# Kernel tuning notes

Hardware: AMD Instinct MI355X
Metric: run time of the kernel (lower is better)

Reference implementation:

```python
"""Hybrid streaming-encoder trunk: 4 interleaved layers (Mamba-2 SSD / short gated conv),
each followed by a gated ConvFFN, all with sandwich RMSNorm.

Input  x: (BATCH, SEQ, D_MODEL) float32.
Output  : (BATCH, SEQ, D_MODEL) float32.
Layer i uses token mixer (i mod 2): 0 -> Mamba-2 SSD, 1 -> short gated convolution.
All mixers are causal in time (causal convs, forward recurrence), hence chunk-causal.
"""
import jax, jax.numpy as jnp
from jax import lax
import numpy as np

D_MODEL = 1024
BATCH = 4
SEQ = 4096
DEPTH = 4

CHUNK = 64
N_MIXERS = 2
EPS = 1e-6

SSD_EXPAND = 2
SSD_D_INNER = SSD_EXPAND * D_MODEL
SSD_HEAD_DIM = 64
SSD_N_HEADS = SSD_D_INNER // SSD_HEAD_DIM
SSD_N_GROUPS = 8
SSD_D_STATE = 128
SSD_CONV_W = 4
SSD_BC_DIM = SSD_N_GROUPS * SSD_D_STATE
SSD_CONV_DIM = SSD_D_INNER + 2 * SSD_BC_DIM
SSD_IN_DIM = SSD_D_INNER + SSD_CONV_DIM + SSD_N_HEADS

SC_WIDTH = D_MODEL
SC_CONV_W = 3

FFN_HIDDEN = 2816
FFN_CONV_W = 3

N_SSD_LAYERS = (DEPTH + 1) // 2
N_SC_LAYERS = DEPTH // 2


def rms_norm(x, g):
    xf = x.astype(jnp.float32)
    y = xf * lax.rsqrt(jnp.mean(xf * xf, axis=-1, keepdims=True) + EPS)
    return (y * g.astype(jnp.float32)).astype(x.dtype)


def causal_dwconv(x, w, b=None):
    """Depthwise causal conv over positions. x: (B, L, C), w: (K, C), b: (C,)."""
    k = w.shape[0]
    length = x.shape[1]
    xp = jnp.pad(x, ((0, 0), (k - 1, 0), (0, 0)))
    out = xp[:, 0:length] * w[0]
    for t in range(1, k):
        out = out + xp[:, t:t + length] * w[t]
    if b is not None:
        out = out + b
    return out


def ssd_scan(x, dt, a_head, b_in, c_in):
    """Chunked SSD. x: (b,l,h,p), dt: (b,l,h) f32, a_head: (h,) negative,
    b_in/c_in: (b,l,g,n). Returns y: (b,l,h,p) float32."""
    bsz, length, h, p = x.shape
    g, n = b_in.shape[2], b_in.shape[3]
    r = h // g
    nc = length // CHUNK
    xf = (x.astype(jnp.float32) * dt[..., None]).reshape(bsz, nc, CHUNK, g, r, p)
    a = (dt * a_head).reshape(bsz, nc, CHUNK, g, r)
    a = jnp.moveaxis(a, 2, -1)
    a_cs = jnp.cumsum(a, axis=-1)
    bc = b_in.astype(jnp.float32).reshape(bsz, nc, CHUNK, g, n)
    cc = c_in.astype(jnp.float32).reshape(bsz, nc, CHUNK, g, n)
    seg = a_cs[..., :, None] - a_cs[..., None, :]
    tri = jnp.tril(jnp.ones((CHUNK, CHUNK), dtype=bool))
    lmat = jnp.exp(jnp.where(tri, seg, -jnp.inf))
    cb = jnp.einsum("bclgn,bcsgn->bcgls", cc, bc)
    y_diag = jnp.einsum("bcgls,bcgrls,bcsgrp->bclgrp", cb, lmat, xf)
    decay_states = jnp.exp(a_cs[..., -1:] - a_cs)
    states = jnp.einsum("bclgn,bcgrl,bclgrp->bcgrpn", bc, decay_states, xf)
    chunk_decay = jnp.exp(a_cs[..., -1])

    def step(s, inp):
        st, dec = inp
        return s * dec[..., None, None] + st, s

    init = jnp.zeros((bsz, g, r, p, n), jnp.float32)
    _, prev = lax.scan(step, init, (jnp.moveaxis(states, 1, 0), jnp.moveaxis(chunk_decay, 1, 0)))
    prev = jnp.moveaxis(prev, 0, 1)
    y_off = jnp.einsum("bclgn,bcgrpn,bcgrl->bclgrp", cc, prev, jnp.exp(a_cs))
    return (y_diag + y_off).reshape(bsz, length, h, p)


def ssd_mixer(h, w_in, conv_w, conv_b, dt_bias, a_log, d_skip, norm_w, w_out):
    bsz, length, _ = h.shape
    zxbcdt = h @ w_in
    z = zxbcdt[..., :SSD_D_INNER]
    xbc = zxbcdt[..., SSD_D_INNER:SSD_D_INNER + SSD_CONV_DIM]
    dt_raw = zxbcdt[..., SSD_D_INNER + SSD_CONV_DIM:]
    xbc = jax.nn.silu(causal_dwconv(xbc, conv_w, conv_b))
    xs = xbc[..., :SSD_D_INNER].reshape(bsz, length, SSD_N_HEADS, SSD_HEAD_DIM)
    bs = xbc[..., SSD_D_INNER:SSD_D_INNER + SSD_BC_DIM].reshape(bsz, length, SSD_N_GROUPS, SSD_D_STATE)
    cs = xbc[..., SSD_D_INNER + SSD_BC_DIM:].reshape(bsz, length, SSD_N_GROUPS, SSD_D_STATE)
    dt = jax.nn.softplus(dt_raw.astype(jnp.float32) + dt_bias.astype(jnp.float32))
    a_head = -jnp.exp(a_log.astype(jnp.float32))
    y = ssd_scan(xs, dt, a_head, bs, cs)
    y = y + xs.astype(jnp.float32) * d_skip.astype(jnp.float32)[:, None]
    y = y.reshape(bsz, length, SSD_D_INNER).astype(h.dtype)
    y = rms_norm(y * jax.nn.silu(z), norm_w)
    return y @ w_out


def shortconv_mixer(h, w_in, conv_w, w_out):
    bcv = h @ w_in
    gb = bcv[..., :SC_WIDTH]
    gc = bcv[..., SC_WIDTH:2 * SC_WIDTH]
    v = bcv[..., 2 * SC_WIDTH:]
    u = causal_dwconv(gc * v, conv_w)
    return (gb * u) @ w_out


def conv_ffn(h, w_up, conv_w, conv_b, w_down):
    up = h @ w_up
    gate = causal_dwconv(up[..., :FFN_HIDDEN], conv_w, conv_b)
    val = up[..., FFN_HIDDEN:]
    return (jax.nn.silu(gate) * val) @ w_down


def setup_inputs(seed: int = 0) -> dict:
    key = jax.random.key(seed)
    ks = jax.random.split(key, 20)
    f32 = jnp.float32
    nrm = lambda k, shape, s: jax.random.normal(k, shape, f32) * s
    x = jax.random.normal(ks[0], (BATCH, SEQ, D_MODEL), f32)
    gains = lambda k: 1.0 + nrm(k, (DEPTH, D_MODEL), 0.02)
    dt0 = jnp.exp(jax.random.uniform(ks[8], (N_SSD_LAYERS, SSD_N_HEADS), f32,
                                     np.float32(np.log(1e-3)), np.float32(np.log(1e-1))))
    return {
        "x": x,
        "mix_pre_g": gains(ks[1]),
        "mix_post_g": gains(ks[2]),
        "ffn_pre_g": gains(ks[3]),
        "ffn_post_g": gains(ks[4]),
        "ssd_w_in": nrm(ks[5], (N_SSD_LAYERS, D_MODEL, SSD_IN_DIM), D_MODEL ** -0.5),
        "ssd_conv_w": nrm(ks[6], (N_SSD_LAYERS, SSD_CONV_W, SSD_CONV_DIM), SSD_CONV_W ** -0.5),
        "ssd_conv_b": nrm(ks[7], (N_SSD_LAYERS, SSD_CONV_DIM), 0.01),
        "ssd_dt_bias": dt0 + jnp.log(-jnp.expm1(-dt0)),
        "ssd_A_log": jnp.log(jax.random.uniform(ks[9], (N_SSD_LAYERS, SSD_N_HEADS), f32, 1.0, 16.0)),
        "ssd_D": 1.0 + nrm(ks[10], (N_SSD_LAYERS, SSD_N_HEADS), 0.1),
        "ssd_norm_w": 1.0 + nrm(ks[11], (N_SSD_LAYERS, SSD_D_INNER), 0.02),
        "ssd_w_out": nrm(ks[12], (N_SSD_LAYERS, SSD_D_INNER, D_MODEL), SSD_D_INNER ** -0.5),
        "sc_w_in": nrm(ks[13], (N_SC_LAYERS, D_MODEL, 3 * SC_WIDTH), D_MODEL ** -0.5),
        "sc_conv_w": nrm(ks[14], (N_SC_LAYERS, SC_CONV_W, SC_WIDTH), SC_CONV_W ** -0.5),
        "sc_w_out": nrm(ks[15], (N_SC_LAYERS, SC_WIDTH, D_MODEL), SC_WIDTH ** -0.5),
        "ffn_w_up": nrm(ks[16], (DEPTH, D_MODEL, 2 * FFN_HIDDEN), D_MODEL ** -0.5),
        "ffn_conv_w": nrm(ks[17], (DEPTH, FFN_CONV_W, FFN_HIDDEN), FFN_CONV_W ** -0.5),
        "ffn_conv_b": nrm(ks[18], (DEPTH, FFN_HIDDEN), 0.01),
        "ffn_w_down": nrm(ks[19], (DEPTH, FFN_HIDDEN, D_MODEL), FFN_HIDDEN ** -0.5),
    }


def reference(x, mix_pre_g, mix_post_g, ffn_pre_g, ffn_post_g,
              ssd_w_in, ssd_conv_w, ssd_conv_b, ssd_dt_bias, ssd_A_log, ssd_D,
              ssd_norm_w, ssd_w_out, sc_w_in, sc_conv_w, sc_w_out,
              ffn_w_up, ffn_conv_w, ffn_conv_b, ffn_w_down):
    for i in range(DEPTH):
        j = i // N_MIXERS
        h = rms_norm(x, mix_pre_g[i])
        if i % N_MIXERS == 0:
            m = ssd_mixer(h, ssd_w_in[j], ssd_conv_w[j], ssd_conv_b[j], ssd_dt_bias[j],
                          ssd_A_log[j], ssd_D[j], ssd_norm_w[j], ssd_w_out[j])
        else:
            m = shortconv_mixer(h, sc_w_in[j], sc_conv_w[j], sc_w_out[j])
        x = x + rms_norm(m, mix_post_g[i])
        f = conv_ffn(rms_norm(x, ffn_pre_g[i]), ffn_w_up[i], ffn_conv_w[i], ffn_conv_b[i], ffn_w_down[i])
        x = x + rms_norm(f, ffn_post_g[i])
    return x
```

## Files before the change

### kernel.hip

```cpp
#include <hip/hip_runtime.h>
#include <hip/hip_cooperative_groups.h>
#include <cstdio>
#include <cstdint>
namespace cg = cooperative_groups;

#ifndef ONE_LAUNCH
#define ONE_LAUNCH 1
#endif
#ifndef FAST_SSD
#define FAST_SSD 1
#endif
#ifndef PROBE
#define PROBE 0
#endif
#ifndef HIDE_CONV
#define HIDE_CONV 0
#endif
#ifndef FUSE_RESID
#define FUSE_RESID 1
#endif
#ifndef FAST_GEMM
#define FAST_GEMM 1
#endif

// ... 37 lines not shown
constexpr size_t WS_SSQY = WS_SSQP + (size_t)M_ * 16 * 4;
constexpr size_t WS_BAR = WS_SSQY + (size_t)2 * M_ * 8;
constexpr size_t WS_CNT = WS_BAR + 16384;
constexpr size_t WS_XCH = WS_CNT + 16384;
constexpr size_t WS_END = WS_XCH + (size_t)64 * 4 * 256 * 4;
constexpr float SSQ_FIX = 16777216.f, SSQ_UNFIX = 1.0f / 16777216.f;
static_assert(WS_END <= 369098752ull, "workspace budget");

#if HIDE_CONV
constexpr unsigned CONV_PREP_MASK = 0x0001u;
#else
constexpr unsigned CONV_PREP_MASK = 0xFFFFu;
#endif
struct Args { const float* in[20]; float* out; unsigned char* ws; int ph_lo, ph_hi; };

__device__ __forceinline__ unsigned pk2(float lo, float hi) { unsigned r; asm volatile("v_cvt_pk_bf16_f32 %0, %1, %2" : "=v"(r) : "v"(lo), "v"(hi)); return r; }
__device__ __forceinline__ float bf_lo(unsigned w) { return __uint_as_float(w << 16); }
__device__ __forceinline__ float bf_hi(unsigned w) { return __uint_as_float(w & 0xffff0000u); }
__device__ __forceinline__ float bf2f(bf16_t h) { return __uint_as_float(((unsigned)h) << 16); }
__device__ __forceinline__ void unpack8(const uint4 v, float* f) {
    f[0] = bf_lo(v.x); f[1] = bf_hi(v.x); f[2] = bf_lo(v.y); f[3] = bf_hi(v.y); f[4] = bf_lo(v.z); f[5] = bf_hi(v.z); f[6] = bf_lo(v.w); f[7] = bf_hi(v.w);
}
__device__ __forceinline__ uint4 pack8(const float* f) { uint4 o; o.x = pk2(f[0], f[1]); o.y = pk2(f[2], f[3]); o.z = pk2(f[4], f[5]); o.w = pk2(f[6], f[7]); return o; }
__device__ __forceinline__ float silu_f(float x) { return x * __builtin_amdgcn_rcpf(1.0f + __expf(-x)); }
__device__ __forceinline__ float softplus_f(float x) { return x > 20.f ? x : log1pf(__expf(x)); }
__device__ __forceinline__ int opaque_tid() { int t = threadIdx.x; asm volatile("" : "+v"(t)); return t; }
__device__ __forceinline__ float rsx(const float* ssqx, int row) { const f32x4 p = *(const f32x4*)(ssqx + (size_t)row * 4); return rsqrtf(((p[0] + p[1]) + (p[2] + p[3])) * (1.0f / 1024.f) + EPS_); }
__device__ __forceinline__ float wave_sum(float v) {
#pragma unroll
    for (int o = 1; o < 64; o <<= 1) v += __shfl_xor(v, o);
    return v;
}


struct RsCache { LAS float* tab; int pm; };
__device__ __forceinline__ void rs_cache_fill(RsCache& C, const float* ssqx, int pm, int wr, int lane) {
    if (C.pm != pm) {
        C.tab[lane] = rsx(ssqx, pm * 256 + wr * 64 + lane); C.tab[64 + lane] = rsx(ssqx, pm * 256 + 128 + wr * 64 + lane);
        C.pm = pm;
    }
}

#define XB_TMO      128
#define XB_XCNT(j)  (256  + 64 * (j))
#define XB_XSUB(j)  (1280 + 64 * (j))
#define XB_XGEN(j)  (2304 + 64 * (j))
#define XB_TOP      3328
#define XB_TOPGEN   3392
#define XCD_BAR_WORDS 3456
#define XB_SPIN_CAP (1u << 20)
__device__ __forceinline__ unsigned xb_ld(unsigned* p)              { return __hip_atomic_load(p, __ATOMIC_RELAXED, __HIP_MEMORY_SCOPE_AGENT); }
__device__ __forceinline__ unsigned xb_add(unsigned* p, unsigned v) { return __hip_atomic_fetch_add(p, v, __ATOMIC_RELAXED, __HIP_MEMORY_SCOPE_AGENT); }
__device__ __forceinline__ unsigned xb_xcc_id() { return (unsigned)__builtin_amdgcn_s_getreg((3 << 11) | 20) & 0xFu; }
#define XB_SPIN(cond, bar) do { unsigned _sp = 0; while (cond) { \
    if ((++_sp & 255u) == 0u) { if (xb_ld(&(bar)[XB_TMO])) break; if (_sp > XB_SPIN_CAP) { atomicAdd(&(bar)[XB_TMO], 1u); break; } } } } while (0)
struct XcdBarrier { unsigned* bar; unsigned x; volatile LAS unsigned* st; };
__device__ __forceinline__ XcdBarrier xcd_barrier_post(unsigned* bar, volatile LAS unsigned* st) {
    XcdBarrier b; b.bar = bar; b.x = xb_xcc_id(); b.st = st;
    if (threadIdx.x == 0) (void)xb_add(&bar[XB_XCNT(b.x)], 1u);
    return b;
}
__device__ __forceinline__ void xcd_barrier_complete(unsigned* bar, unsigned x, unsigned& nloc, unsigned& nx) {
    const unsigned G = gridDim.x * gridDim.y * gridDim.z;
    unsigned sum, cnt, mine, sp = 0u;
    for (;;) {
        sum = 0u; cnt = 0u; mine = 0u;
#pragma unroll
        for (unsigned jx = 0; jx < 16; ++jx) { const unsigned c = xb_ld(&bar[XB_XCNT(jx)]); sum += c; cnt += (c > 0u) ? 1u : 0u; mine = (jx == x) ? c : mine; }
        if (sum == G) break;
        __builtin_amdgcn_s_sleep(1);
        if ((++sp & 255u) == 0u) { if (xb_ld(&bar[XB_TMO])) break; if (sp > XB_SPIN_CAP) { atomicAdd(&bar[XB_TMO], 1u); break; } }
    }
    nloc = mine > 0u ? mine : 1u; nx = cnt > 0u ? cnt : 1u;
}
__device__ __forceinline__ void xcd_barrier(const XcdBarrier& b) {
    asm volatile("s_waitcnt vmcnt(0)" ::: "memory");
    __syncthreads();
    if (threadIdx.x == 0) {
        unsigned* bar = b.bar;
        __builtin_amdgcn_s_waitcnt(0);
        unsigned nloc = b.st[0], nx = b.st[1];
        if (nloc == 0u) { xcd_barrier_complete(bar, b.x, nloc, nx); b.st[0] = nloc; b.st[1] = nx; }
        const unsigned old = xb_add(&bar[XB_XSUB(b.x)], 1u);
        const unsigned gen = old / nloc;
        if (old + 1u == (gen + 1u) * nloc) {
            __builtin_amdgcn_fence(__ATOMIC_RELEASE, "agent");
            asm volatile("s_waitcnt vmcnt(0)" ::: "memory");
            const unsigned og = xb_add(&bar[XB_TOP], 1u);
            const unsigned tg = og / nx;
            if (og + 1u == (tg + 1u) * nx) xb_add(&bar[XB_TOPGEN], 1u);
            else XB_SPIN(xb_ld(&bar[XB_TOPGEN]) == tg, bar);
            __builtin_amdgcn_fence(__ATOMIC_ACQUIRE, "agent");
            xb_add(&bar[XB_XGEN(b.x)], 1u);
            asm volatile("s_waitcnt vmcnt(0)" ::: "memory");
        } else {
            XB_SPIN(xb_ld(&bar[XB_XGEN(b.x)]) == gen, bar);
            __builtin_amdgcn_fence(__ATOMIC_ACQUIRE, "agent");
            asm volatile("s_waitcnt vmcnt(0)" ::: "memory");
        }
    }
    __syncthreads();
}

namespace pg8 {
constexpr int BM = 256, BK = 64, HALF = 128, HTB = HALF * BK * 2, STAGE_BYTES = 8 * HTB, NXCD = 8, WGM = 8;
__host__ __device__ __forceinline__ int lds_byte(int r, int c) { const int st = (r >> 4) * 2 + (c >> 5), rr = r & 15, cc = c & 31, ob = rr * 64 + cc * 2; return st * 1024 + (ob ^ (((ob >> 9) & 1) << 5)); }
__host__ __device__ __forceinline__ void stage_rc(int b, int& R, int& C) { const int st = b / 1024, sb = b % 1024, swz = sb ^ (((sb >> 9) & 1) << 5); R = (st >> 1) * 16 + swz / 64; C = (st & 1) * 32 + (swz % 64) / 2; }
// ... 347 lines not shown
                }
                q += __shfl_xor(q, 16); q += __shfl_xor(q, 32);
                if (fq == 0) P[rl * 4 + wc] = q;
            }
            asm volatile("" ::: "memory");
        }
        asm volatile("s_waitcnt lgkmcnt(0)" ::: "memory"); __builtin_amdgcn_s_barrier(); asm volatile("" ::: "memory");
        if (tid < 256 && !outf) { const f32x4 p = *(const LAS f32x4*)(P + tid * 4); ssqx[(size_t)(u.pm * 256 + tid) * 4 + u.pn] = (p[0] + p[1]) + (p[2] + p[3]); }
    }
};

template <int CTRL> __device__ __forceinline__ float dppz(float x) { return __builtin_bit_cast(float, __builtin_amdgcn_update_dpp(0, __builtin_bit_cast(int, x), CTRL, 0xf, 0xf, true)); }
struct EpiFfnUp {
    static constexpr bool AFTER_DRAIN = false;
    bf16_t* act; const float* rs; const float* cw; const float* cb; bf16_t* sideg; bf16_t* sidev;
    __device__ __forceinline__ void fast(const f32x4 (&acc)[2][2][4][2], const pg8::Unit& u, int wr, int wc, int fr, int fq, RsCache& rsc) const {
        asm volatile("" : "+v"(fr), "+v"(fq));
        rs_cache_fill(rsc, rs, u.pm, wr, fq * 16 + fr);
        typedef float f32x2 __attribute__((ext_vector_type(2)));
        const int ch = u.pn * 128 + wc * 32 + 8 * fq;
        f32x2 w0[4], w1[4], w2[4], bb[4];
#pragma unroll
        for (int h = 0; h < 2; ++h) { const f32x4 t0 = *(const f32x4*)(cw + ch + 4 * h), t1 = *(const f32x4*)(cw + FH + ch + 4 * h), t2 = *(const f32x4*)(cw + 2 * FH + ch + 4 * h), t3 = *(const f32x4*)(cb + ch + 4 * h);
            w0[2 * h] = (f32x2){t0[0], t0[1]}; w0[2 * h + 1] = (f32x2){t0[2], t0[3]}; w1[2 * h] = (f32x2){t1[0], t1[1]}; w1[2 * h + 1] = (f32x2){t1[2], t1[3]};
            w2[2 * h] = (f32x2){t2[0], t2[1]}; w2[2 * h + 1] = (f32x2){t2[2], t2[3]}; bb[2 * h] = (f32x2){t3[0], t3[1]}; bb[2 * h + 1] = (f32x2){t3[2], t3[3]}; }
#pragma unroll
        for (int ai = 0; ai < 2; ++ai) {
            const int rowb = u.pm * 256 + ai * 128 + wr * 64, blk = rowb >> 6;
            f32x2 gp[4];
#pragma unroll
            for (int m = 0; m < 4; ++m) {
                const int row = rowb + m * 16 + fr; const float s = rsc.tab[ai * 64 + m * 16 + fr]; const f32x2 s2 = (f32x2){s, s};
                f32x2 g[4], o[4], v[4];
#pragma unroll
                for (int cp = 0; cp < 4; ++cp) { const int n = cp >> 1, e0 = (cp & 1) * 2;
                    g[cp] = (f32x2){acc[ai][0][m][n][e0], acc[ai][0][m][n][e0 + 1]} * s2; v[cp] = (f32x2){acc[ai][1][m][n][e0], acc[ai][1][m][n][e0 + 1]} * s2; }
#pragma unroll
                for (int cp = 0; cp < 4; ++cp) {
                    f32x2 p1 = (f32x2){dppz<0x111>(g[cp].x), dppz<0x111>(g[cp].y)}, p2 = (f32x2){dppz<0x112>(g[cp].x), dppz<0x112>(g[cp].y)};
                    if (m > 0) { p1 += (f32x2){dppz<0x10F>(gp[cp].x), dppz<0x10F>(gp[cp].y)}; p2 += (f32x2){dppz<0x10E>(gp[cp].x), dppz<0x10E>(gp[cp].y)}; }
                    const f32x2 gv = bb[cp] + w0[cp] * p2 + w1[cp] * p1 + w2[cp] * g[cp];
                    const f32x2 ea = gv * (-1.44269504089f);
                    f32x2 ex; ex.x = __builtin_amdgcn_exp2f(ea.x); ex.y = __builtin_amdgcn_exp2f(ea.y);
                    const f32x2 dn = ex + 1.0f;
                    f32x2 rc; rc.x = __builtin_amdgcn_rcpf(dn.x); rc.y = __builtin_amdgcn_rcpf(dn.y);
                    o[cp] = (gv * rc) * v[cp];
                }
                if (m > 0 || fr >= 2) { uint4 w; w.x = pk2(o[0].x, o[0].y); w.y = pk2(o[1].x, o[1].y); w.z = pk2(o[2].x, o[2].y); w.w = pk2(o[3].x, o[3].y); *(uint4*)(act + (size_t)row * FH + ch) = w; }
                if (m == 0 && fr < 2) { uint4 w; w.x = pk2(g[0].x, g[0].y); w.y = pk2(g[1].x, g[1].y); w.z = pk2(g[2].x, g[2].y); w.w = pk2(g[3].x, g[3].y); *(uint4*)(sideg + ((size_t)blk * 4 + fr) * FH + ch) = w;
                    uint4 q; q.x = pk2(v[0].x, v[0].y); q.y = pk2(v[1].x, v[1].y); q.z = pk2(v[2].x, v[2].y); q.w = pk2(v[3].x, v[3].y); *(uint4*)(sidev + ((size_t)blk * 2 + fr) * FH + ch) = q; }
                if (m == 3 && fr >= 14) { uint4 w; w.x = pk2(g[0].x, g[0].y); w.y = pk2(g[1].x, g[1].y); w.z = pk2(g[2].x, g[2].y); w.w = pk2(g[3].x, g[3].y); *(uint4*)(sideg + ((size_t)blk * 4 + 2 + (fr - 14)) * FH + ch) = w; }
#pragma unroll
                for (int cp = 0; cp < 4; ++cp) gp[cp] = g[cp];
                asm volatile("" ::: "memory");
            }
        }
    }
};
__device__ __forceinline__ void phase_ffn_fixup(const Args& a, int li, const pg8::StaticOrder& S) {
    bf16_t* act = (bf16_t*)(a.ws + WS_BIG); const bf16_t* sideg = (const bf16_t*)(a.ws + WS_SIDEG); const bf16_t* sidev = (const bf16_t*)(a.ws + WS_SIDEV);
    const float* cw = a.in[17] + (size_t)li * 3 * FH; const float* cb = a.in[18] + (size_t)li * FH;
    const int tid = opaque_tid();
    pg8::Unit u;
    for (int ui = 0; S.next(ui, u); ++ui) {
        if (tid < FH / 8) {
            const int ch = tid * 8;
            float w0[8], w1[8], w2[8], bb[8];
#pragma unroll
            for (int h = 0; h < 2; ++h) { const f32x4 t0 = *(const f32x4*)(cw + ch + 4 * h), t1 = *(const f32x4*)(cw + FH + ch + 4 * h), t2 = *(const f32x4*)(cw + 2 * FH + ch + 4 * h), t3 = *(const f32x4*)(cb + ch + 4 * h);
#pragma unroll
                for (int e = 0; e < 4; ++e) { w0[4 * h + e] = t0[e]; w1[4 * h + e] = t1[e]; w2[4 * h + e] = t2[e]; bb[4 * h + e] = t3[e]; } }
            uint4 pg2[4], pg3[4], og0[4], og1[4], ov0[4], ov1[4];
#pragma unroll
            for (int k = 0; k < 4; ++k) {
                const int blk = u.pm * 4 + k; const bool bstart = (blk & 63) == 0;
                const int pb = bstart ? blk : blk - 1;
                pg2[k] = *(const uint4*)(sideg + ((size_t)pb * 4 + 2) * FH + ch); pg3[k] = *(const uint4*)(sideg + ((size_t)pb * 4 + 3) * FH + ch);
                if (bstart) { pg2[k] = make_uint4(0, 0, 0, 0); pg3[k] = make_uint4(0, 0, 0, 0); }
                og0[k] = *(const uint4*)(sideg + ((size_t)blk * 4 + 0) * FH + ch); og1[k] = *(const uint4*)(sideg + ((size_t)blk * 4 + 1) * FH + ch);
                ov0[k] = *(const uint4*)(sidev + ((size_t)blk * 2 + 0) * FH + ch); ov1[k] = *(const uint4*)(sidev + ((size_t)blk * 2 + 1) * FH + ch);
            }
#pragma unroll
            for (int k = 0; k < 4; ++k) {
                const int blk = u.pm * 4 + k;
                float gm2[8], gm1[8], g0[8], g1[8], v0[8], v1[8], o0[8], o1[8];
                unpack8(pg2[k], gm2); unpack8(pg3[k], gm1); unpack8(og0[k], g0); unpack8(og1[k], g1); unpack8(ov0[k], v0); unpack8(ov1[k], v1);
#pragma unroll
                for (int e = 0; e < 8; ++e) {
                    o0[e] = silu_f(bb[e] + w0[e] * gm2[e] + w1[e] * gm1[e] + w2[e] * g0[e]) * v0[e];
                    o1[e] = silu_f(bb[e] + w0[e] * gm1[e] + w1[e] * g0[e] + w2[e] * g1[e]) * v1[e];
                }
                *(uint4*)(act + (size_t)(blk * 64) * FH + ch) = pack8(o0); *(uint4*)(act + (size_t)(blk * 64 + 1) * FH + ch) = pack8(o1);
            }
        }
    }
    asm volatile("s_waitcnt vmcnt(0)" ::: "memory");
    __syncthreads();
}

__device__ __forceinline__ void p0_transpose_item(const float* W, int K, int N, bf16_t* WT, const float* ks, float* scr, int item, int lane, int ilv) {
    const int nblk = N / 32, kb = item / nblk, nb = item % nblk, k0 = 64 * kb, n0 = 32 * nb;
    const int d0 = ilv == 0 ? n0 : ilv == 1 ? (n0 < FH ? 256 * (n0 / 128) + (n0 % 128) : 256 * ((n0 - FH) / 128) + 128 + ((n0 - FH) % 128))
                 : (n0 < 1024 ? 2048 + n0 : n0 < 2048 ? 256 * ((n0 - 1024) / 128) + ((n0 - 1024) % 128) : 256 * ((n0 - 2048) / 128) + 128 + ((n0 - 2048) % 128));
#pragma unroll 8
    for (int i = 0; i < 32; ++i) { const int kk = 2 * i + (lane >> 5); scr[kk * 33 + (lane & 31)] = W[(size_t)(k0 + kk) * N + n0 + (lane & 31)]; }
    __builtin_amdgcn_fence(__ATOMIC_RELEASE, "wavefront"); __builtin_amdgcn_wave_barrier();
    const int c = lane & 7;
    float sc[8];
#pragma unroll
    for (int q = 0; q < 8; ++q) sc[q] = ks ? ks[k0 + 8 * c + q] : 1.0f;
#pragma unroll
    for (int jj = 0; jj < 4; ++jj) { const int n = (lane >> 3) + 8 * jj; const float* s = scr + (8 * c) * 33 + n;
        uint4 o; o.x = pk2(s[0 * 33] * sc[0], s[1 * 33] * sc[1]); o.y = pk2(s[2 * 33] * sc[2], s[3 * 33] * sc[3]); o.z = pk2(s[4 * 33] * sc[4], s[5 * 33] * sc[5]); o.w = pk2(s[6 * 33] * sc[6], s[7 * 33] * sc[7]);
        *(uint4*)(WT + (size_t)(d0 + n) * K + k0 + 8 * c) = o; }
    __builtin_amdgcn_fence(__ATOMIC_RELEASE, "wavefront"); __builtin_amdgcn_wave_barrier();
}

__device__ __forceinline__ void convert_weights(const Args& a, float* ldsf, unsigned mask, int wb, int nwb) {
    const int tid = opaque_tid(), lane = tid & 63, wave = tid >> 6;
    const int gw = wb * NWAVES + wave, NGW = nwb * NWAVES;
    float* scr = ldsf + wave * 2304;
    unsigned char* ws = a.ws;
    for (int q = 0; q < 16; ++q) {
        const int mi = (q + 1) & 15;
        if (!((mask >> mi) & 1u)) continue;
        const float* W; bf16_t* WT; const float* ks; int K, N;
        if (mi < 2) { const int j = mi; W = a.in[5] + (size_t)j * 1024 * SSD_IN_N; K = 1024; N = SSD_IN_N; WT = (bf16_t*)(ws + WS_SSDIN + j * SZ_SSDIN1); ks = a.in[1] + (2 * j) * 1024; }
        else if (mi < 4) { const int j = mi - 2; W = a.in[12] + (size_t)j * 2048 * 1024; K = 2048; N = 1024; WT = (bf16_t*)(ws + WS_SSDOUT + j * SZ_SSDOUT1); ks = a.in[11] + j * 2048; }
        else if (mi < 6) { const int j = mi - 4; W = a.in[13] + (size_t)j * 1024 * 3072; K = 1024; N = 3072; WT = (bf16_t*)(ws + WS_SCIN + j * SZ_SCIN1); ks = a.in[1] + (2 * j + 1) * 1024; }
        else if (mi < 8) { const int j = mi - 6; W = a.in[15] + (size_t)j * 1024 * 1024; K = 1024; N = 1024; WT = (bf16_t*)(ws + WS_SCOUT + j * SZ_SCOUT1); ks = nullptr; }
        else if (mi < 12) { const int i = mi - 8; W = a.in[16] + (size_t)i * 1024 * FH2; K = 1024; N = FH2; WT = (bf16_t*)(ws + WS_FUP + i * SZ_FUP1); ks = a.in[3] + i * 1024; }
        else { const int i = mi - 12; W = a.in[19] + (size_t)i * FH * 1024; K = FH; N = 1024; WT = (bf16_t*)(ws + WS_FDN + i * SZ_FDN1); ks = nullptr; }
        const int nitems = (K / 64) * (N / 32);
        for (int it = gw; it < nitems; it += NGW) p0_transpose_item(W, K, N, WT, ks, scr, it, lane, (mi >= 8 && mi < 12) ? 1 : ((mi >= 4 && mi < 6) ? 2 : 0));
    }
}
__device__ __forceinline__ void phase_prep(const Args& a, float* ldsf) {
    const int tid = opaque_tid(), lane = tid & 63, wave = tid >> 6;
    const int gw = blockIdx.x * NWAVES + wave, NGW = gridDim.x * NWAVES;
    unsigned char* ws = a.ws;
    convert_weights(a, ldsf, CONV_PREP_MASK, (int)blockIdx.x, (int)gridDim.x);
    {
        const int gt = blockIdx.x * NTHREADS + tid, NGT = gridDim.x * NTHREADS;
        const int per = (SSD_IN_PAD - SSD_IN_N) * 1024 * 2 / 16;
        for (int i = gt; i < 2 * per; i += NGT) { const int j = i / per, r = i % per; ((uint4*)(ws + WS_SSDIN + j * SZ_SSDIN1 + (size_t)SSD_IN_N * 1024 * 2))[r] = make_uint4(0, 0, 0, 0); }
        for (int i = gt; i < 2 * M_; i += NGT) ((unsigned long long*)(ws + WS_SSQY))[i] = 0ull;
    }
    const float* x = a.in[0]; bf16_t* XB = (bf16_t*)(ws + WS_XB); float* RSX = (float*)(ws + WS_RSX);
    for (int row = gw; row < M_; row += NGW) {
        float s2 = 0.f;
#pragma unroll
        for (int jj = 0; jj < 4; ++jj) {
            const size_t idx = (size_t)row * 1024 + 256 * jj + 4 * lane;
            const f32x4 v = *(const f32x4*)(x + idx);
            u32x2 w; w.x = pk2(v[0], v[1]); w.y = pk2(v[2], v[3]); *(u32x2*)(XB + idx) = w;
            s2 += (v[0] * v[0] + v[1] * v[1]) + (v[2] * v[2] + v[3] * v[3]);
        }
        s2 = wave_sum(s2);
        if (lane == 0) *(f32x4*)(RSX + (size_t)row * 4) = (f32x4){s2, 0.f, 0.f, 0.f};
    }
}

__device__ __forceinline__ void phase_resid(const Args& a, const float* gain, bool last, const bf16_t* F, int ldf) {
    const int tid = opaque_tid(), lane = tid & 63, wave = tid >> 6;
    const int gw = blockIdx.x * NWAVES + wave, NGW = gridDim.x * NWAVES;
    bf16_t* XB = (bf16_t*)(a.ws + WS_XB); float* RSX = (float*)(a.ws + WS_RSX); const float* ssqp = (const float*)(a.ws + WS_SSQP);
    f32x4 g4[4];
#pragma unroll
    for (int jj = 0; jj < 4; ++jj) g4[jj] = *(const f32x4*)(gain + 256 * jj + 4 * lane);
    for (int row = gw; row < M_; row += NGW) {
        float p = lane < 16 ? ssqp[(size_t)row * 16 + lane] : 0.f;
        p = wave_sum(p);
        const float rs = rsqrtf(p * (1.0f / 1024.f) + EPS_);
        float s2 = 0.f;
#pragma unroll
        for (int jj = 0; jj < 4; ++jj) {
            const size_t idx = (size_t)row * 1024 + 256 * jj + 4 * lane;
// ... 184 lines not shown
    if (has_dt) {
        const float* RSX = (const float*)(a.ws + WS_RSX); float* DT = (float*)(a.ws + WS_DT); const float* dt_bias = a.in[8] + j * 32;
        const int row = drow0 + c16; const float s = rsx(RSX, row);
        const f32x4 b0 = *(const f32x4*)(dt_bias + 4 * q4), b1 = *(const f32x4*)(dt_bias + 16 + 4 * q4);
        f32x4 o0, o1;
#pragma unroll
        for (int e = 0; e < 4; ++e) { o0[e] = softplus_f(d0[e] * s + b0[e]); o1[e] = softplus_f(d1[e] * s + b1[e]); }
        *(f32x4*)(DT + (size_t)row * 32 + 4 * q4) = o0; *(f32x4*)(DT + (size_t)row * 32 + 16 + 4 * q4) = o1;
    }
}

__device__ __forceinline__ void phase_ssd_scan_naive(const Args& a, int j) {
    bf16_t* BIG = (bf16_t*)(a.ws + WS_BIG); const float* DT = (const float*)(a.ws + WS_DT); unsigned long long* SSQY = (unsigned long long*)(a.ws + WS_SSQY) + (size_t)j * M_;
    const float* A_log = a.in[9] + j * 32; const float* Dp = a.in[10] + j * 32;
    const int tid = opaque_tid(), lane = tid & 63, p = tid >> 3, q = tid & 7;
    for (int item = blockIdx.x; item < 128; item += gridDim.x) {
        const int b = item >> 5, h = item & 31, g = h >> 2;
        const float Ah = -__expf(A_log[h]), Dh = Dp[h];
        float st[16];
#pragma unroll
        for (int k = 0; k < 16; ++k) st[k] = 0.f;
        for (int t = 0; t < SEQ_; ++t) {
            const size_t row = (size_t)b * SEQ_ + t;
            bf16_t* r = BIG + row * BIGW;
            const float dtv = DT[row * 32 + h];
            const float xv = bf2f(r[DI_ + h * 64 + p]);
            const float zv = bf2f(r[h * 64 + p]);
            float Bf[16], Cf[16];
            unpack8(*(const uint4*)(r + 4096 + g * 128 + q * 16), Bf); unpack8(*(const uint4*)(r + 4096 + g * 128 + q * 16 + 8), Bf + 8);
            unpack8(*(const uint4*)(r + 5120 + g * 128 + q * 16), Cf); unpack8(*(const uint4*)(r + 5120 + g * 128 + q * 16 + 8), Cf + 8);
            const float dA = __expf(dtv * Ah), xdt = xv * dtv;
            float acc = 0.f;
#pragma unroll
            for (int k = 0; k < 16; ++k) { st[k] = st[k] * dA + xdt * Bf[k]; acc += Cf[k] * st[k]; }
            acc += __shfl_xor(acc, 1); acc += __shfl_xor(acc, 2); acc += __shfl_xor(acc, 4);
            const float y = acc + Dh * xv;
            const float yg = y * silu_f(zv);
            float sq = (q == 0) ? yg * yg : 0.f;
            sq = wave_sum(sq);
            if (q == 0) r[h * 64 + p] = (bf16_t)(pk2(yg, 0.f) & 0xffffu);
            if (lane == 0) atomicAdd(&SSQY[row], (unsigned long long)(sq * SSQ_FIX + 0.5f));
        }
    }
}


struct SsdRegs { uint4 rb[2], rc[2], rx; u32x2 rz; float rdt; };
struct SsdItem { int b, h, ph, g; float Ah, Dh; unsigned offB[2], offC[2], offX, offZ, offDT; };
__device__ __forceinline__ void ssd_load(SsdRegs& R, const bf16_t* BIG, const float* DT, const SsdItem& I, int cc, int wave) {
    const size_t r0 = (size_t)I.b * SEQ_ + (size_t)cc * 64;
    const char* cb = (const char*)BIG + r0 * (BIGW * 2); const char* cd = (const char*)DT + r0 * 128;
#pragma unroll
    for (int i = 0; i < 2; ++i) { R.rb[i] = *(const uint4*)(cb + I.offB[i]); R.rc[i] = *(const uint4*)(cb + I.offC[i]); }
    R.rx = *(const uint4*)(cb + I.offX);
    R.rz = *(const u32x2*)(cb + I.offZ);
    R.rdt = *(const float*)(cd + I.offDT);
}
template <bool DRY>
__device__ __forceinline__ void ssd_chunk(SsdRegs& R, f32x4 (&st)[2], LAS unsigned char* L, bf16_t* BIG, const float* DT, float* SSQY, const SsdItem& I, int c, int tid, int lane, int wave, int li, int pi, int c16, int q4) {
    constexpr int PC = 272, PT = 144;
    constexpr int PB = 288, PX = 96;
    constexpr int CS = 0, BS = 17408, XW = 34816, XI0 = 53248, GG = 65536, SB0 = 74752, SCT = 92160;
    const int XI = XI0 + (c & 1) * 6144, SB = SB0 + (c & 1) * 8704;
    const int trB = (8 * q4 + (c16 >> 2)) * PC + (c16 & 3) * 8, trX = (8 * q4 + (c16 >> 2)) * PX + (c16 & 3) * 8;
#define SSD_TR(base, pitch, troff, ct, kk) __builtin_shufflevector( \
        __builtin_amdgcn_ds_read_tr16_b64_v4i16((LAS s16x4*)(L + (base) + (troff) + (kk) * 32 * (pitch) + (ct) * 32)), \
        __builtin_amdgcn_ds_read_tr16_b64_v4i16((LAS s16x4*)(L + (base) + (troff) + (kk) * 32 * (pitch) + 4 * (pitch) + (ct) * 32)), 0, 1, 2, 3, 4, 5, 6, 7)
#define SSD_FRAG(base, pitch, r0, kk) (*(const LAS bf16x8*)(L + (base) + ((r0) + c16) * (pitch) + (kk) * 64 + q4 * 16))
    const size_t row0 = (size_t)I.b * SEQ_ + (size_t)c * 64;
    const float dtl = R.rdt;
    float acs = dtl * I.Ah;
    acs += dppz<0x111>(acs); acs += dppz<0x112>(acs); acs += dppz<0x114>(acs); acs += dppz<0x118>(acs);
    acs += __builtin_bit_cast(float, __builtin_amdgcn_update_dpp(0, __builtin_bit_cast(int, acs), 0x142, 0xa, 0xf, false));
    acs += __builtin_bit_cast(float, __builtin_amdgcn_update_dpp(0, __builtin_bit_cast(int, acs), 0x143, 0xc, 0xf, false));
    const float tot = __builtin_bit_cast(float, __builtin_amdgcn_readlane(__builtin_bit_cast(int, acs), 63));
    const float wl = dtl * __expf(tot - acs), etot = __expf(tot);
    LAS unsigned char* SCW = L + SCT + wave * 512;
    *(LAS float*)(SCW + lane * 4) = acs; *(LAS float*)(SCW + 256 + lane * 4) = dtl;
#pragma unroll
    for (int pt = 0; pt < 2; ++pt) { u32x2 w; w.x = pk2(st[pt][0], st[pt][1]); w.y = pk2(st[pt][2], st[pt][3]); *(LAS u32x2*)(L + SB + (16 * pt + c16) * PC + (16 * wave + 4 * q4) * 2) = w; }
#pragma unroll
    for (int i = 0; i < 2; ++i) {
        const int id = tid + 512 * i; *(LAS u32x4*)(L + CS + (id >> 4) * PC + (id & 15) * 16) = (u32x4){R.rc[i].x, R.rc[i].y, R.rc[i].z, R.rc[i].w};
        const int n8 = wave + 8 * i; *(LAS u32x4*)(L + BS + lane * PC + n8 * 16) = (u32x4){R.rb[i].x, R.rb[i].y, R.rb[i].z, R.rb[i].w};
    }
    if (wave < 4) *(LAS u32x4*)(L + XI + lane * PX + wave * 16) = (u32x4){R.rx.x, R.rx.y, R.rx.z, R.rx.w};
    else { float f[8]; unpack8(R.rx, f);
        u32x4 xwv; xwv.x = pk2(f[0] * wl, f[1] * wl); xwv.y = pk2(f[2] * wl, f[3] * wl); xwv.z = pk2(f[4] * wl, f[5] * wl); xwv.w = pk2(f[6] * wl, f[7] * wl);
        *(LAS u32x4*)(L + XW + lane * PX + (wave & 3) * 16) = xwv; }
    const u32x2 zc = R.rz;
    __syncthreads();
    if (c + 2 < 64) ssd_load(R, BIG, DT, I, c + 2, wave);
    bf16x8 cfr[4];
    f32x4 stn[2];
    bf16x8 xfr[2][2], bwf[2];
#pragma unroll
    for (int ord = 0; ord < 2; ++ord) {
      if ((ord == 0) == (wave < 4)) {
#pragma unroll
    for (int kk = 0; kk < 4; ++kk) cfr[kk] = SSD_FRAG(CS, PC, 16 * li, kk);
    {
        const int l = 16 * li + c16; const float acs_l = *(const LAS float*)(SCW + l * 4);
#pragma unroll
        for (int t = 0; t < 2; ++t) {
            const int si = 2 * pi + t;
            u32x2 w; w.x = 0u; w.y = 0u;
            if (si <= li) {
                f32x4 d = (f32x4){0.f, 0.f, 0.f, 0.f};
#pragma unroll
                for (int kk = 0; kk < 4; ++kk) d = __builtin_amdgcn_mfma_f32_16x16x32_bf16(SSD_FRAG(BS, PC, 16 * si, kk), cfr[kk], d, 0, 0, 0);
                float gv[4];
                const f32x4 acs_s = *(const LAS f32x4*)(SCW + (16 * si + 4 * q4) * 4), dt_s = *(const LAS f32x4*)(SCW + 256 + (16 * si + 4 * q4) * 4);
#pragma unroll
                for (int e = 0; e < 4; ++e) gv[e] = d[e] * __expf(acs_l - acs_s[e]) * dt_s[e];
                if (si == li) {
#pragma unroll
                    for (int e = 0; e < 4; ++e) gv[e] = (4 * q4 + e <= c16) ? gv[e] : 0.f;
                }
                w.x = pk2(gv[0], gv[1]); w.y = pk2(gv[2], gv[3]);
            }
            *(LAS u32x2*)(L + GG + l * PT + (16 * si + 4 * q4) * 2) = w;
        }
    }

      } else {
#pragma unroll
    for (int kk = 0; kk < 2; ++kk) { bwf[kk] = SSD_TR(BS, PC, trB, wave, kk); xfr[0][kk] = SSD_TR(XW, PX, trX, 0, kk); xfr[1][kk] = SSD_TR(XW, PX, trX, 1, kk); }
#pragma unroll
    for (int pt = 0; pt < 2; ++pt) {
        f32x4 d = st[pt] * etot;
#pragma unroll
        for (int kk = 0; kk < 2; ++kk) d = __builtin_amdgcn_mfma_f32_16x16x32_bf16(bwf[kk], xfr[pt][kk], d, 0, 0, 0);
        stn[pt] = d;
    }

      }
    }
    const bf16x8 xy0 = SSD_TR(XI, PX, trX, pi, 0), xy1 = SSD_TR(XI, PX, trX, pi, 1);
    st[0] = stn[0]; st[1] = stn[1];
    __syncthreads();
    {
        f32x4 d1 = (f32x4){0.f, 0.f, 0.f, 0.f}, d2 = (f32x4){0.f, 0.f, 0.f, 0.f};
#pragma unroll
        for (int kk = 0; kk < 2; ++kk) d1 = __builtin_amdgcn_mfma_f32_16x16x32_bf16(kk ? xy1 : xy0, SSD_FRAG(GG, PT, 16 * li, kk), d1, 0, 0, 0);
#pragma unroll
        for (int kk = 0; kk < 4; ++kk) d2 = __builtin_amdgcn_mfma_f32_16x16x32_bf16(SSD_FRAG(SB, PC, 16 * pi, kk), cfr[kk], d2, 0, 0, 0);
        const int l = 16 * li + c16; const float ea_l = __expf(*(const LAS float*)(SCW + l * 4));
        const float zf[4] = {bf_lo(zc.x), bf_hi(zc.x), bf_lo(zc.y), bf_hi(zc.y)};
        float yg[4], sq = 0.f;
        const u32x2 xr = *(const LAS u32x2*)(L + XI + l * PX + (16 * pi + 4 * q4) * 2);
        const float xs[4] = {bf_lo(xr.x), bf_hi(xr.x), bf_lo(xr.y), bf_hi(xr.y)};
#pragma unroll
        for (int e = 0; e < 4; ++e) { const float xv = xs[e];
            const float y = d1[e] + ea_l * d2[e] + I.Dh * xv; yg[e] = y * silu_f(zf[e]); sq += yg[e] * yg[e]; }
        u32x2 w; w.x = pk2(yg[0], yg[1]); w.y = pk2(yg[2], yg[3]);
        if (!DRY) *(u32x2*)((char*)BIG + row0 * (BIGW * 2) + I.offZ) = w;
        sq += __shfl_xor(sq, 16); sq += __shfl_xor(sq, 32);
        if (DRY) { if (sq == 12345.678f) SSQY[0] = 1.f; } else if (q4 == 0) SSQY[(size_t)(I.h * 4 + I.ph * 2 + pi) * M_ + row0 + l] = sq;
    }
#undef SSD_FRAG
#undef SSD_TR
}
template <bool DRY>
__device__ __forceinline__ void phase_ssd_scan(const Args& a, int j, unsigned char* lds_raw) {
    LAS unsigned char* L = (LAS unsigned char*)lds_raw;
    bf16_t* BIG = (bf16_t*)(a.ws + WS_BIG); const float* DT = (const float*)(a.ws + WS_DT); float* SSQY = (float*)(a.ws + WS_SSQ128);
    const float* A_log = a.in[9] + j * 32; const float* Dp = a.in[10] + j * 32;
    const int tid = opaque_tid(), lane = tid & 63, wave = __builtin_amdgcn_readfirstlane(tid >> 6);
    const int role = (wave == 1) ? 6 : ((wave == 6) ? 1 : wave);
    const int c16 = lane & 15, q4 = lane >> 4, li = role >> 1, pi = role & 1;
    for (int it = blockIdx.x; it < 256; it += gridDim.x) {
        const int xc = it & 7, slot = it >> 3, pair = xc + 8 * (slot >> 3), sub = slot & 7;
        SsdItem I; I.b = pair >> 3; I.g = pair & 7; I.h = I.g * 4 + (sub >> 1); I.ph = sub & 1;
        I.Ah = -__expf(A_log[I.h]); I.Dh = Dp[I.h];
#pragma unroll
        for (int i = 0; i < 2; ++i) { I.offB[i] = (unsigned)(lane * BIGW + 4096 + I.g * 128 + (wave + 8 * i) * 8) * 2u; const int id = tid + 512 * i; I.offC[i] = (unsigned)((id >> 4) * BIGW + 5120 + I.g * 128 + (id & 15) * 8) * 2u; }
        I.offX = (unsigned)(lane * BIGW + DI_ + I.h * 64 + I.ph * 32 + (wave & 3) * 8) * 2u;
        I.offZ = (unsigned)((16 * li + c16) * BIGW + I.h * 64 + I.ph * 32 + 16 * pi + 4 * q4) * 2u;
        I.offDT = (unsigned)(lane * 32 + I.h) * 4u;
        f32x4 st[2]; st[0] = (f32x4){0.f, 0.f, 0.f, 0.f}; st[1] = (f32x4){0.f, 0.f, 0.f, 0.f};
        SsdRegs R0, R1; R0.rx = make_uint4(0, 0, 0, 0); R1.rx = make_uint4(0, 0, 0, 0);
        ssd_load(R0, BIG, DT, I, 0, wave);
        ssd_load(R1, BIG, DT, I, 1, wave);
        for (int c = 0; c < 64; c += 2) {
            ssd_chunk<DRY>(R0, st, L, BIG, DT, SSQY, I, c, tid, lane, wave, li, pi, c16, q4);
            ssd_chunk<DRY>(R1, st, L, BIG, DT, SSQY, I, c + 1, tid, lane, wave, li, pi, c16, q4);
        }
    }
}

constexpr int NPH = 1 + 9 * 4;
__host__ __device__ inline bool phase_exists(int ph) { if (ph == 0) return true; const int li = (ph - 1) / 9, s = (ph - 1) % 9; return !((li & 1) && s == 2) && s != 6; }

__global__ void __launch_bounds__(NTHREADS, 2) mk_fwd(Args a) {
    extern __shared__ __attribute__((aligned(16))) unsigned char lds[];
    unsigned char* ws = a.ws;
    bf16_t* XB = (bf16_t*)(ws + WS_XB); bf16_t* BIG = (bf16_t*)(ws + WS_BIG); float* RSX = (float*)(ws + WS_RSX); float* SSQP = (float*)(ws + WS_SSQP);
    volatile LAS unsigned* bst = (volatile LAS unsigned*)((LAS unsigned char*)lds + 131072);
    if (threadIdx.x == 0) { bst[0] = 0u; bst[1] = 0u; }
    __syncthreads();
    (void)xcd_barrier_post((unsigned*)(ws + WS_BAR), bst);
    const bool fusedres = (FUSE_RESID != 0) && (gridDim.x == 256) && (a.ph_hi - a.ph_lo > 1);
    bool first = true;
    for (int ph = a.ph_lo; ph < a.ph_hi; ++ph) {
        if (!phase_exists(ph)) continue;
        if (fusedres && ph > 0 && ((ph - 1) % 9 == 4 || (ph - 1) % 9 == 8)) continue;
        if (!first) { XcdBarrier xbar; xbar.bar = (unsigned*)(ws + WS_BAR); xbar.x = xb_xcc_id(); xbar.st = bst; xcd_barrier(xbar); if (PROBE == 2) xcd_barrier(xbar); }
        first = false;
        if (ph == 0) { phase_prep(a, (float*)lds); continue; }
        const int li = (ph - 1) / 9, s = (ph - 1) % 9, j = li >> 1; const bool ssd = !(li & 1);
        int kind = -1; const bf16_t* A = nullptr; int lda = 0; const bf16_t* Bt = nullptr; int N = 0, K = 0;
        bf16_t* outp = nullptr; int ldc = 0; const float* ssq_in = nullptr; float inv_k = 0.f;
        if (s == 0 && ssd) { kind = 0; A = XB; lda = 1024; Bt = (const bf16_t*)(ws + WS_SSDIN + j * SZ_SSDIN1); N = BIGW; K = 1024; }
        else if (s == 0) { kind = 1; A = XB; lda = 1024; Bt = (const bf16_t*)(ws + WS_SCIN + j * SZ_SCIN1); N = SCW3; K = 1024; outp = BIG; ldc = 2048; }
        else if (s == 5) { kind = 3; A = XB; lda = 1024; Bt = (const bf16_t*)(ws + WS_FUP + li * SZ_FUP1); N = FH2; K = 1024; }
        else if (s == 3 && ssd) { kind = 2; A = BIG; lda = BIGW; Bt = (const bf16_t*)(ws + WS_SSDOUT + j * SZ_SSDOUT1); N = 1024; K = DI_; outp = BIG + DI_; ldc = BIGW; ssq_in = (const float*)(ws + WS_SSQ128); inv_k = 1.0f / 2048.f; }
        else if (s == 3) { kind = 2; A = BIG; lda = 2048; Bt = (const bf16_t*)(ws + WS_SCOUT + j * SZ_SCOUT1); N = 1024; K = 1024; outp = BIG + 1024; ldc = 2048; }
        else if (s == 7) { kind = 2; A = BIG; lda = FH; Bt = (const bf16_t*)(ws + WS_FDN + li * SZ_FDN1); N = 1024; K = FH; outp = BIG + (size_t)M_ * FH; ldc = 1024; }
        if (kind >= 0) {
          for (int rep = 0; rep < (PROBE == 1 ? 2 : 1); ++rep) {
#if FAST_GEMM
            pg8::Gemm g{A, lda, Bt, M_, N, K}; pg8::StaticOrder S; S.init(M_, N, (int)gridDim.x, (int)blockIdx.x);
            if (s == 7) phase_ffn_fixup(a, li, S);
            if (kind == 0) { EpiSsdIn E{BIG, (float*)(ws + WS_DT), (bf16_t*)(ws + WS_HALO), RSX, a.in[8] + j * 32}; pg8::gemm_phase<EpiSsdIn>((LAS unsigned char*)lds, g, S, E); }
            else if (kind == 1) { EpiPlain E{outp, ldc, RSX}; pg8::gemm_phase<EpiPlain>((LAS unsigned char*)lds, g, S, E); }
            else if (kind == 3) { EpiFfnUp E{BIG, RSX, a.in[17] + (size_t)li * 3 * FH, a.in[18] + (size_t)li * FH, (bf16_t*)(ws + WS_SIDEG), (bf16_t*)(ws + WS_SIDEV)}; pg8::gemm_phase<EpiFfnUp>((LAS unsigned char*)lds, g, S, E); }
            else if (fusedres) { EpiOutFused E{ssq_in, inv_k, XB, (li == 3 && s == 7) ? a.out : nullptr, (s == 3 ? a.in[2] : a.in[4]) + li * 1024, RSX, (float*)(ws + WS_XCH), (unsigned*)(ws + WS_CNT), 16u * (unsigned)(li * 2 + (s == 7 ? 1 : 0) + 1)};
                pg8::gemm_phase<EpiOutFused>((LAS unsigned char*)lds, g, S, E); }
            else { EpiOut E{outp, ldc, ssq_in, inv_k, SSQP}; pg8::gemm_phase<EpiOut>((LAS unsigned char*)lds, g, S, E); }
#if HIDE_CONV
// ... 66 lines not shown
```

Measured before the change: 2.636 ms.

## Revert SSD chunk to decay-scaled B, add spin sleep, simplify weight order

The SSD chunk step goes back to scaling B, rather than x, by the decay weight, and writes it to a separate LDS buffer. Only waves 0-3 now load x, and the x fragments already read for the state update are reused for the output step. The two half-wave branches that split the work by role are removed. Separately, the barrier spin loop gains an s_sleep, the convert_weights loop order changes, and a compiler memory barrier in the FFN epilogue is dropped. All waves now do the same state-update work, which may serialise what was previously overlapped.

```diff
diff --git a/kernel.hip b/kernel.hip
--- a/kernel.hip
+++ b/kernel.hip
@@ -113,7 +113,7 @@
 __device__ __forceinline__ unsigned xb_ld(unsigned* p)              { return __hip_atomic_load(p, __ATOMIC_RELAXED, __HIP_MEMORY_SCOPE_AGENT); }
 __device__ __forceinline__ unsigned xb_add(unsigned* p, unsigned v) { return __hip_atomic_fetch_add(p, v, __ATOMIC_RELAXED, __HIP_MEMORY_SCOPE_AGENT); }
 __device__ __forceinline__ unsigned xb_xcc_id() { return (unsigned)__builtin_amdgcn_s_getreg((3 << 11) | 20) & 0xFu; }
-#define XB_SPIN(cond, bar) do { unsigned _sp = 0; while (cond) { \
+#define XB_SPIN(cond, bar) do { unsigned _sp = 0; while (cond) { __builtin_amdgcn_s_sleep(1); \
     if ((++_sp & 255u) == 0u) { if (xb_ld(&(bar)[XB_TMO])) break; if (_sp > XB_SPIN_CAP) { atomicAdd(&(bar)[XB_TMO], 1u); break; } } } } while (0)
 struct XcdBarrier { unsigned* bar; unsigned x; volatile LAS unsigned* st; };
 __device__ __forceinline__ XcdBarrier xcd_barrier_post(unsigned* bar, volatile LAS unsigned* st) {
@@ -567,7 +567,6 @@
                 if (m == 3 && fr >= 14) { uint4 w; w.x = pk2(g[0].x, g[0].y); w.y = pk2(g[1].x, g[1].y); w.z = pk2(g[2].x, g[2].y); w.w = pk2(g[3].x, g[3].y); *(uint4*)(sideg + ((size_t)blk * 4 + 2 + (fr - 14)) * FH + ch) = w; }
 #pragma unroll
                 for (int cp = 0; cp < 4; ++cp) gp[cp] = g[cp];
-                asm volatile("" ::: "memory");
             }
         }
     }
@@ -636,8 +635,7 @@
     const int gw = wb * NWAVES + wave, NGW = nwb * NWAVES;
     float* scr = ldsf + wave * 2304;
     unsigned char* ws = a.ws;
-    for (int q = 0; q < 16; ++q) {
-        const int mi = (q + 1) & 15;
+    for (int mi = 0; mi < 16; ++mi) {
         if (!((mask >> mi) & 1u)) continue;
         const float* W; bf16_t* WT; const float* ks; int K, N;
         if (mi < 2) { const int j = mi; W = a.in[5] + (size_t)j * 1024 * SSD_IN_N; K = 1024; N = SSD_IN_N; WT = (bf16_t*)(ws + WS_SSDIN + j * SZ_SSDIN1); ks = a.in[1] + (2 * j) * 1024; }
@@ -928,7 +926,7 @@
     const char* cb = (const char*)BIG + r0 * (BIGW * 2); const char* cd = (const char*)DT + r0 * 128;
 #pragma unroll
     for (int i = 0; i < 2; ++i) { R.rb[i] = *(const uint4*)(cb + I.offB[i]); R.rc[i] = *(const uint4*)(cb + I.offC[i]); }
-    R.rx = *(const uint4*)(cb + I.offX);
+    if (wave < 4) R.rx = *(const uint4*)(cb + I.offX);
     R.rz = *(const u32x2*)(cb + I.offZ);
     R.rdt = *(const float*)(cd + I.offDT);
 }
@@ -936,9 +934,9 @@
 __device__ __forceinline__ void ssd_chunk(SsdRegs& R, f32x4 (&st)[2], LAS unsigned char* L, bf16_t* BIG, const float* DT, float* SSQY, const SsdItem& I, int c, int tid, int lane, int wave, int li, int pi, int c16, int q4) {
     constexpr int PC = 272, PT = 144;
     constexpr int PB = 288, PX = 96;
-    constexpr int CS = 0, BS = 17408, XW = 34816, XI0 = 53248, GG = 65536, SB0 = 74752, SCT = 92160;
+    constexpr int CS = 0, BS = 17408, BW = 34816, XI0 = 53248, GG = 65536, SB0 = 74752, SCT = 92160;
     const int XI = XI0 + (c & 1) * 6144, SB = SB0 + (c & 1) * 8704;
-    const int trB = (8 * q4 + (c16 >> 2)) * PC + (c16 & 3) * 8, trX = (8 * q4 + (c16 >> 2)) * PX + (c16 & 3) * 8;
+    const int trB = (8 * q4 + (c16 >> 2)) * PB + (c16 & 3) * 8, trX = (8 * q4 + (c16 >> 2)) * PX + (c16 & 3) * 8;
 #define SSD_TR(base, pitch, troff, ct, kk) __builtin_shufflevector( \
         __builtin_amdgcn_ds_read_tr16_b64_v4i16((LAS s16x4*)(L + (base) + (troff) + (kk) * 32 * (pitch) + (ct) * 32)), \
         __builtin_amdgcn_ds_read_tr16_b64_v4i16((LAS s16x4*)(L + (base) + (troff) + (kk) * 32 * (pitch) + 4 * (pitch) + (ct) * 32)), 0, 1, 2, 3, 4, 5, 6, 7)
@@ -959,20 +957,15 @@
     for (int i = 0; i < 2; ++i) {
         const int id = tid + 512 * i; *(LAS u32x4*)(L + CS + (id >> 4) * PC + (id & 15) * 16) = (u32x4){R.rc[i].x, R.rc[i].y, R.rc[i].z, R.rc[i].w};
         const int n8 = wave + 8 * i; *(LAS u32x4*)(L + BS + lane * PC + n8 * 16) = (u32x4){R.rb[i].x, R.rb[i].y, R.rb[i].z, R.rb[i].w};
+        float f[8]; unpack8(R.rb[i], f);
+        u32x4 bwv; bwv.x = pk2(f[0] * wl, f[1] * wl); bwv.y = pk2(f[2] * wl, f[3] * wl); bwv.z = pk2(f[4] * wl, f[5] * wl); bwv.w = pk2(f[6] * wl, f[7] * wl);
+        *(LAS u32x4*)(L + BW + lane * PB + n8 * 16) = bwv;
     }
     if (wave < 4) *(LAS u32x4*)(L + XI + lane * PX + wave * 16) = (u32x4){R.rx.x, R.rx.y, R.rx.z, R.rx.w};
-    else { float f[8]; unpack8(R.rx, f);
-        u32x4 xwv; xwv.x = pk2(f[0] * wl, f[1] * wl); xwv.y = pk2(f[2] * wl, f[3] * wl); xwv.z = pk2(f[4] * wl, f[5] * wl); xwv.w = pk2(f[6] * wl, f[7] * wl);
-        *(LAS u32x4*)(L + XW + lane * PX + (wave & 3) * 16) = xwv; }
     const u32x2 zc = R.rz;
     __syncthreads();
     if (c + 2 < 64) ssd_load(R, BIG, DT, I, c + 2, wave);
     bf16x8 cfr[4];
-    f32x4 stn[2];
-    bf16x8 xfr[2][2], bwf[2];
-#pragma unroll
-    for (int ord = 0; ord < 2; ++ord) {
-      if ((ord == 0) == (wave < 4)) {
 #pragma unroll
     for (int kk = 0; kk < 4; ++kk) cfr[kk] = SSD_FRAG(CS, PC, 16 * li, kk);
     {
@@ -998,10 +991,10 @@
             *(LAS u32x2*)(L + GG + l * PT + (16 * si + 4 * q4) * 2) = w;
         }
     }
-
-      } else {
-#pragma unroll
-    for (int kk = 0; kk < 2; ++kk) { bwf[kk] = SSD_TR(BS, PC, trB, wave, kk); xfr[0][kk] = SSD_TR(XW, PX, trX, 0, kk); xfr[1][kk] = SSD_TR(XW, PX, trX, 1, kk); }
+    f32x4 stn[2];
+    bf16x8 xfr[2][2], bwf[2];
+#pragma unroll
+    for (int kk = 0; kk < 2; ++kk) { bwf[kk] = SSD_TR(BW, PB, trB, wave, kk); xfr[0][kk] = SSD_TR(XI, PX, trX, 0, kk); xfr[1][kk] = SSD_TR(XI, PX, trX, 1, kk); }
 #pragma unroll
     for (int pt = 0; pt < 2; ++pt) {
         f32x4 d = st[pt] * etot;
@@ -1009,10 +1002,7 @@
         for (int kk = 0; kk < 2; ++kk) d = __builtin_amdgcn_mfma_f32_16x16x32_bf16(bwf[kk], xfr[pt][kk], d, 0, 0, 0);
         stn[pt] = d;
     }
-
-      }
-    }
-    const bf16x8 xy0 = SSD_TR(XI, PX, trX, pi, 0), xy1 = SSD_TR(XI, PX, trX, pi, 1);
+    const bf16x8 xy0 = pi ? xfr[1][0] : xfr[0][0], xy1 = pi ? xfr[1][1] : xfr[0][1];
     st[0] = stn[0]; st[1] = stn[1];
     __syncthreads();
     {
@@ -1051,7 +1041,7 @@
         I.Ah = -__expf(A_log[I.h]); I.Dh = Dp[I.h];
 #pragma unroll
         for (int i = 0; i < 2; ++i) { I.offB[i] = (unsigned)(lane * BIGW + 4096 + I.g * 128 + (wave + 8 * i) * 8) * 2u; const int id = tid + 512 * i; I.offC[i] = (unsigned)((id >> 4) * BIGW + 5120 + I.g * 128 + (id & 15) * 8) * 2u; }
-        I.offX = (unsigned)(lane * BIGW + DI_ + I.h * 64 + I.ph * 32 + (wave & 3) * 8) * 2u;
+        I.offX = (unsigned)(lane * BIGW + DI_ + I.h * 64 + I.ph * 32 + wave * 8) * 2u;
         I.offZ = (unsigned)((16 * li + c16) * BIGW + I.h * 64 + I.ph * 32 + 16 * pi + 4 * q4) * 2u;
         I.offDT = (unsigned)(lane * 32 + I.h) * 4u;
         f32x4 st[2]; st[0] = (f32x4){0.f, 0.f, 0.f, 0.f}; st[1] = (f32x4){0.f, 0.f, 0.f, 0.f};
```

Result: no change. 2.605 ms, median of 2 (-1.2%).
